# Kernel optimization log

Measured on AMD Instinct MI355X. Metric: run time of the kernel, lower is better.

Reference implementation:

```python
import jax, jax.numpy as jnp
from jax import lax

D_MODEL = 1024
BATCH = 2
SEQ = 16384
DEPTH = 4

GRID_W = 64
CTX_LEN = 256

N_GROUPS = 4
GROUP_W = D_MODEL // N_GROUPS
HEAD_DIM = GROUP_W // 4

SGU_HEADS = 4
SGU_CHUNK = 128
MLSTM_HEADS = 4
MLSTM_CHUNK = 128
QK_CONV = 3
ATT_HEADS = 4
ATT_KV_HEADS = 2
ATT_GROUP = ATT_HEADS // ATT_KV_HEADS
ATT_BLOCK = 128
WINDOW = 128
ROPE_BASE = 10000.0
AXIS_ROT = HEAD_DIM // 2
AXIS_FREQ = AXIS_ROT // 2
POOL_WINDOWS = (2, 4, 8, 16)
POOL_CH = GROUP_W // len(POOL_WINDOWS)
FFN_HIDDEN = -(-(8 * D_MODEL) // (3 * 256)) * 256

EPS = 1e-6

SGU_COLS = 2 * GROUP_W
MLSTM_COLS = 4 * GROUP_W + 4 * MLSTM_HEADS
ATT_Q = ATT_HEADS * HEAD_DIM
ATT_KV = ATT_KV_HEADS * HEAD_DIM
ATT_COLS = ATT_Q + 2 * ATT_KV
POOL_COLS = GROUP_W
OFF_MLSTM = SGU_COLS
OFF_ATT = OFF_MLSTM + MLSTM_COLS
OFF_POOL = OFF_ATT + ATT_COLS
IN_COLS = OFF_POOL + POOL_COLS


F32 = jnp.float32


def rms_norm(x, g):
    xf = x.astype(F32)
    y = xf * lax.rsqrt(jnp.mean(xf * xf, axis=-1, keepdims=True) + EPS)
    return (y * g.astype(F32)).astype(x.dtype)


def layer_norm(x):
    xf = x.astype(F32)
    mu = jnp.mean(xf, axis=-1, keepdims=True)
    xc = xf - mu
    return xc * lax.rsqrt(jnp.mean(xc * xc, axis=-1, keepdims=True) + EPS)


def modulate(h, shift, scale):
    return h * (1 + scale) + shift


def axial_rope_tables(n_tokens):
    rows = n_tokens // GRID_W
    row = jnp.broadcast_to(jnp.arange(rows)[:, None], (rows, GRID_W)).reshape(-1).astype(F32)
    col = jnp.broadcast_to(jnp.arange(GRID_W)[None, :], (rows, GRID_W)).reshape(-1).astype(F32)
    inv = jnp.power(ROPE_BASE, -jnp.arange(AXIS_FREQ, dtype=F32) * 2.0 / AXIS_ROT)
    ar = row[:, None] * inv
    ac = col[:, None] * inv
    ang = jnp.concatenate([ar, ar, ac, ac], axis=-1)
    return jnp.cos(ang), jnp.sin(ang)


def apply_rope(x, cos, sin):
    xs = x.reshape(x.shape[:-1] + (2, 2, AXIS_FREQ))
    rot = jnp.stack([-xs[..., 1, :], xs[..., 0, :]], axis=-2).reshape(x.shape)
    c = cos[None, :, None, :].astype(x.dtype)
    s = sin[None, :, None, :].astype(x.dtype)
    return x * c + rot * s


def spatial_gating(z, w_s, b_s):
    B, N, _ = z.shape
    z = jax.nn.gelu(z)
    u, v = z[..., :GROUP_W], z[..., GROUP_W:]
    nc = N // SGU_CHUNK
    vh = layer_norm(v.reshape(B, nc, SGU_CHUNK, SGU_HEADS, GROUP_W // SGU_HEADS)).astype(z.dtype)
    mixed = jnp.einsum('hts,bnshd->bnthd', w_s, vh) + b_s.T[None, None, :, :, None]
    return u * mixed.reshape(B, N, GROUP_W)


def short_conv(x, w):
    n = x.shape[1]
    p = QK_CONV // 2
    xp = jnp.pad(x, ((0, 0), (p, p), (0, 0)))
    out = xp[:, 0:n] * w[0]
    for j in range(1, QK_CONV):
        out = out + xp[:, j:j + n] * w[j]
    return out


def mlstm_chunk_scan(q, k, v, log_i, log_f, state):
    B, H, N, dh = q.shape
    nc = N // MLSTM_CHUNK

    def chunks(a):
        a = a.reshape((B, H, nc, MLSTM_CHUNK) + a.shape[3:])
        return jnp.moveaxis(a, 2, 0)

    tril = jnp.tril(jnp.ones((MLSTM_CHUNK, MLSTM_CHUNK), dtype=bool))

    def step(carry, xs):
        C, n, m = carry
        qc, kc, vc, li, lf = xs
        b = jnp.cumsum(lf, axis=-1)
        d_ts = jnp.where(tril, b[..., :, None] - b[..., None, :] + li[..., None, :], -jnp.inf)
        m_t = jnp.maximum(b + m[..., None], jnp.max(d_ts, axis=-1))
        inter = jnp.exp(b + m[..., None] - m_t)
        s = jnp.einsum('bhtd,bhsd->bhts', qc, kc) * jnp.exp(d_ts - m_t[..., None])
        num = inter[..., None] * jnp.einsum('bhtd,bhde->bhte', qc, C) + jnp.einsum('bhts,bhse->bhte', s, vc)
        den = inter * jnp.einsum('bhtd,bhd->bht', qc, n) + jnp.sum(s, axis=-1)
        h = num / jnp.maximum(jnp.abs(den), jnp.exp(-m_t))[..., None]
        b_end = b[..., -1]
        g = b_end[..., None] - b + li
        m_new = jnp.maximum(b_end + m, jnp.max(g, axis=-1))
        decay = jnp.exp(b_end + m - m_new)
        w = jnp.exp(g - m_new[..., None])
        C_new = decay[..., None, None] * C + jnp.einsum('bhs,bhsd,bhse->bhde', w, kc, vc)
        n_new = decay[..., None] * n + jnp.einsum('bhs,bhsd->bhd', w, kc)
        return (C_new, n_new, m_new), h

    state, hs = lax.scan(step, state, (chunks(q), chunks(k), chunks(v), chunks(log_i), chunks(log_f)))
    h = jnp.moveaxis(hs, 0, 2).reshape(B, H, N, dh)
    return h, state


def mlstm_prep(z, conv_w, gate_b):
    B, N, _ = z.shape
    G = GROUP_W
    qk = jax.nn.silu(short_conv(z[..., :2 * G], conv_w))

    def heads(a):
        return a.reshape(B, N, MLSTM_HEADS, -1).transpose(0, 2, 1, 3).astype(F32)

    q = heads(qk[..., :G])
    k = heads(qk[..., G:]) * (HEAD_DIM ** -0.5)
    v = heads(z[..., 2 * G:3 * G])
    o = jax.nn.sigmoid(z[..., 3 * G:4 * G])
    gates = (z[..., 4 * G:].astype(F32).reshape(B, N, 4, MLSTM_HEADS) + gate_b.astype(F32)).transpose(2, 0, 3, 1)
    gate_logs = (gates[0], jax.nn.log_sigmoid(gates[1]), gates[2], jax.nn.log_sigmoid(gates[3]))
    return q, k, v, o, gate_logs


def mlstm_directions(q, k, v, gate_logs, state_f, state_b):
    li_f, lf_f, li_b, lf_b = gate_logs
    h_f, st_f = mlstm_chunk_scan(q, k, v, li_f, lf_f, state_f)
    flip = lambda a: jnp.flip(a, axis=2)
    h_b, st_b = mlstm_chunk_scan(flip(q), flip(k), flip(v), flip(li_b), flip(lf_b), state_b)
    return h_f + flip(h_b), st_f, st_b


def mlstm_out(h, o, norm_g):
    B, H, N, dh = h.shape
    hn = layer_norm(h.transpose(0, 2, 1, 3)) * norm_g.astype(F32).reshape(H, dh)
    return hn.reshape(B, N, H * dh).astype(o.dtype) * o


def mlstm_mixer(zx, zc, conv_w, gate_b, norm_g, update_ctx):
    B = zx.shape[0]
    zero = (jnp.zeros((B, MLSTM_HEADS, HEAD_DIM, HEAD_DIM), F32),
            jnp.zeros((B, MLSTM_HEADS, HEAD_DIM), F32),
            jnp.zeros((B, MLSTM_HEADS), F32))
    qc, kc, vc, oc, gc = mlstm_prep(zc, conv_w, gate_b)
    h_c, st_f, st_b = mlstm_directions(qc, kc, vc, gc, zero, zero)
    qx, kx, vx, ox, gx = mlstm_prep(zx, conv_w, gate_b)
    h_x, _, _ = mlstm_directions(qx, kx, vx, gx, st_f, st_b)
    out_x = mlstm_out(h_x, ox, norm_g)
    out_c = mlstm_out(h_c, oc, norm_g) if update_ctx else None
    return out_x, out_c


def band_attention(q, k, v, k_ctx, v_ctx, sink):
    B, N = q.shape[:2]
    L = ATT_BLOCK
    nb = N // L
    scale = HEAD_DIM ** -0.5
    qb = q.reshape(B, nb, L, ATT_KV_HEADS, ATT_GROUP, HEAD_DIM)
    pad = ((0, 0), (L, L), (0, 0), (0, 0))
    kp = jnp.pad(k, pad).reshape(B, nb + 2, L, ATT_KV_HEADS, HEAD_DIM)
    vp = jnp.pad(v, pad).reshape(B, nb + 2, L, ATT_KV_HEADS, HEAD_DIM)
    band = lambda a: jnp.concatenate([a[:, :-2], a[:, 1:-1], a[:, 2:]], axis=2)
    kb, vb = band(kp), band(vp)
    s_loc = jnp.einsum('bnqhgd,bnshd->bnhgqs', qb, kb).astype(F32) * scale
    s_ctx = jnp.einsum('bnqhgd,bchd->bnhgqc', qb, k_ctx).astype(F32) * scale
    qpos = jnp.arange(nb)[:, None] * L + jnp.arange(L)[None, :]
    kpos = (jnp.arange(nb)[:, None] - 1) * L + jnp.arange(3 * L)[None, :]
    valid = (jnp.abs(qpos[:, :, None] - kpos[:, None, :]) <= WINDOW) & ((kpos >= 0) & (kpos < N))[:, None, :]
    s_loc = jnp.where(valid[None, :, None, None], s_loc, -jnp.inf)
    s_sink = jnp.broadcast_to(sink.astype(F32).reshape(ATT_KV_HEADS, ATT_GROUP)[None, None, :, :, None, None],
                              s_loc.shape[:-1] + (1,))
    p = jax.nn.softmax(jnp.concatenate([s_loc, s_ctx, s_sink], axis=-1), axis=-1).astype(v.dtype)
    n_loc = 3 * L
    n_ctx = k_ctx.shape[1]
    o = (jnp.einsum('bnhgqs,bnshd->bnqhgd', p[..., :n_loc], vb)
         + jnp.einsum('bnhgqc,bchd->bnqhgd', p[..., n_loc:n_loc + n_ctx], v_ctx))
    return o.reshape(B, N, ATT_HEADS * HEAD_DIM)


def context_attention(q, k, v, sink):
    B, C = q.shape[:2]
    qg = q.reshape(B, C, ATT_KV_HEADS, ATT_GROUP, HEAD_DIM)
    s = jnp.einsum('bqhgd,bchd->bhgqc', qg, k).astype(F32) * (HEAD_DIM ** -0.5)
    s_sink = jnp.broadcast_to(sink.astype(F32).reshape(ATT_KV_HEADS, ATT_GROUP)[None, :, :, None, None],
                              s.shape[:-1] + (1,))
    p = jax.nn.softmax(jnp.concatenate([s, s_sink], axis=-1), axis=-1)[..., :-1].astype(v.dtype)
    return jnp.einsum('bhgqc,bchd->bqhgd', p, v).reshape(B, C, ATT_HEADS * HEAD_DIM)


def attn_mixer(zx, zc, cos, sin, sink, update_ctx):
    def split(z):
        B, N, _ = z.shape
        q = z[..., :ATT_Q].reshape(B, N, ATT_HEADS, HEAD_DIM)
        k = z[..., ATT_Q:ATT_Q + ATT_KV].reshape(B, N, ATT_KV_HEADS, HEAD_DIM)
        v = z[..., ATT_Q + ATT_KV:].reshape(B, N, ATT_KV_HEADS, HEAD_DIM)
        return q, k, v
    qx, kx, vx = split(zx)
    qc, kc, vc = split(zc)
    out_x = band_attention(apply_rope(qx, cos, sin), apply_rope(kx, cos, sin), vx, kc, vc, sink)
    out_c = context_attention(qc, kc, vc, sink) if update_ctx else None
    return out_x, out_c


def pool_mixer(z, pool_w, pool_scale):
    B, N, _ = z.shape
    zg = z.astype(F32).reshape(B, N, len(POOL_WINDOWS), POOL_CH)
    csum = jnp.concatenate([jnp.zeros((B, 1) + zg.shape[2:], F32), jnp.cumsum(zg, axis=1)], axis=1)
    t = jnp.arange(N)
    means = []
    for gi, w in enumerate(POOL_WINDOWS):
# ... rest of the reference not shown
```

## Files before the change

kernel.hip:

```cpp
#include <hip/hip_runtime.h>
#include <hip/hip_cooperative_groups.h>
#include <cstdio>
namespace cg = cooperative_groups;

#define LAS __attribute__((address_space(3)))
#define DEV __device__ __forceinline__
typedef unsigned short bf16_t;
typedef short bf16x8 __attribute__((ext_vector_type(8)));
typedef float f32x4 __attribute__((ext_vector_type(4)));
typedef unsigned u32x4 __attribute__((ext_vector_type(4)));
typedef unsigned u32x2 __attribute__((ext_vector_type(2)));

constexpr int D = 1024, NB = 2, SEQ = 16384, CTXL = 256, DEPTH = 4;
constexpr int RPB = SEQ + CTXL;
constexpr int MROWS = NB * RPB;
constexpr int NCH = RPB / 128;
constexpr int ZS = 2560;
constexpr int INC = 2320;
constexpr int FH = 2816;
constexpr int ZC_SGU = 0, ZC_MQ = 512, ZC_MK = 768, ZC_MV = 1024, ZC_MO = 1280, ZC_MG = 1536;
constexpr int ZC_AQ = 1552, ZC_AK = 1808, ZC_AV = 1936, ZC_POOL = 2064;
constexpr float EPS = 1e-6f;

constexpr size_t WS_A = 0;
// ... 34 lines not shown
DEV float fgelu(float x) { const float y = 0.7978845608f * (x + 0.044715f * x * x * x); const float t = 1.f - 2.f * __builtin_amdgcn_rcpf(__expf(2.f * y) + 1.f); return 0.5f * x * (1.f + t); }
DEV float logsigmoid(float x) { return fminf(x, 0.f) - log1pf(__expf(-fabsf(x))); }
#define DPPF(idbits, v, ctrl, rmask) __builtin_bit_cast(float, __builtin_amdgcn_update_dpp((int)(idbits), __builtin_bit_cast(int, (v)), (ctrl), (rmask), 0xf, false))
DEV float red4_add(float v) { v += __shfl_xor(v, 16); v += __shfl_xor(v, 32); return v; }
DEV float red4_max(float v) { v = fmaxf(v, __shfl_xor(v, 16)); v = fmaxf(v, __shfl_xor(v, 32)); return v; }
DEV float wave_sum(float v) {
    v += DPPF(0, v, 0x128, 0xf); v += DPPF(0, v, 0x124, 0xf); v += DPPF(0, v, 0x122, 0xf); v += DPPF(0, v, 0x121, 0xf);
    return red4_add(v);
}
DEV float wave_max(float v) {
    v = fmaxf(v, DPPF(0xff800000u, v, 0x128, 0xf)); v = fmaxf(v, DPPF(0xff800000u, v, 0x124, 0xf)); v = fmaxf(v, DPPF(0xff800000u, v, 0x122, 0xf)); v = fmaxf(v, DPPF(0xff800000u, v, 0x121, 0xf));
    return red4_max(v);
}
DEV float wave_scan_add(float v, int lane) {
    (void)lane;
    v += DPPF(0, v, 0x111, 0xf); v += DPPF(0, v, 0x112, 0xf); v += DPPF(0, v, 0x114, 0xf); v += DPPF(0, v, 0x118, 0xf);
    v += DPPF(0, v, 0x142, 0xa); v += DPPF(0, v, 0x143, 0xc);
    return v;
}
DEV float wave_scan_max(float v, int lane) {
    (void)lane;
    v = fmaxf(v, DPPF(0xff800000u, v, 0x111, 0xf)); v = fmaxf(v, DPPF(0xff800000u, v, 0x112, 0xf)); v = fmaxf(v, DPPF(0xff800000u, v, 0x114, 0xf)); v = fmaxf(v, DPPF(0xff800000u, v, 0x118, 0xf));
    v = fmaxf(v, DPPF(0xff800000u, v, 0x142, 0xa)); v = fmaxf(v, DPPF(0xff800000u, v, 0x143, 0xc));
    return v;
}
DEV float cummax_prev(float cm) { return fmaxf(DPPF(0xff800000u, cm, 0x111, 0xf), DPPF(0xff800000u, cm, 0x142, 0xe)); }
typedef short v4s __attribute__((ext_vector_type(4)));
DEV bf16x8 tr_frag(const LAS bf16_t* T, int ld, int k0, int n0, int lane) {
    const int g = lane >> 4, q = (lane & 15) >> 2, p = lane & 3;
    const LAS bf16_t* a0 = T + (k0 + 8 * g + q) * ld + n0 + 4 * p;
    const v4s lo = __builtin_amdgcn_ds_read_tr16_b64_v4i16((LAS v4s*)a0), hi = __builtin_amdgcn_ds_read_tr16_b64_v4i16((LAS v4s*)(a0 + 4 * ld));
    return __builtin_shufflevector(lo, hi, 0, 1, 2, 3, 4, 5, 6, 7);
}
template <int K>
DEV f32x4 mma_nt(const LAS bf16_t* X, int ldx, const LAS bf16_t* Y, int ldy, f32x4 acc, int fr, int fq) {
#pragma unroll
    for (int k0 = 0; k0 < K; k0 += 32) {
        const bf16x8 xf = *(const LAS bf16x8*)(X + fr * ldx + k0 + fq * 8);
        const bf16x8 yf = *(const LAS bf16x8*)(Y + fr * ldy + k0 + fq * 8);
        acc = __builtin_amdgcn_mfma_f32_16x16x32_bf16(yf, xf, acc, 0, 0, 0);
    }
    return acc;
}

namespace pg8 {
constexpr int BM = 256, BK = 64, HALF = 128, HTB = HALF * BK * 2, STAGE_BYTES = 8 * HTB, NXCD = 8, WGM = 8;
DEV int lds_byte(int r, int c) { const int st = (r >> 4) * 2 + (c >> 5), rr = r & 15, cc = c & 31, ob = rr * 64 + cc * 2; return st * 1024 + (ob ^ (((ob >> 9) & 1) << 5)); }
DEV void stage_rc(int b, int& R, int& C) { const int st = b / 1024, sb = b % 1024, swz = sb ^ (((sb >> 9) & 1) << 5); R = (st >> 1) * 16 + swz / 64; C = (st & 1) * 32 + (swz % 64) / 2; }
DEV int perm32(int rho) { const int n = rho >> 4, i = rho & 15; return 8 * (i >> 2) + 4 * n + (i & 3); }
struct Unit { int pm, pn; };
DEV int prow(int pm) { return pm * 256 + 256 + ((pm >> 6) << 8); }
struct Gemm { const bf16_t* A; const bf16_t* Bt; int M, N, K; };
struct StaticOrder {
    int nM, nN, nwg, G, c;
    DEV void init(int M, int N, int G_, int c_) { nM = M / BM; nN = N / BM; nwg = nM * nN; G = G_; c = c_; }
    DEV bool next(int i, Unit& u) const {
        const long L = (long)i * G + c; if (L >= nwg) return false;
        int wgid = (int)L; { const int q = nwg / NXCD, r = nwg % NXCD, xcd = wgid % NXCD, off = wgid / NXCD; wgid = (xcd < r ? xcd * (q + 1) : r * (q + 1) + (xcd - r) * q) + off; }
        const int nig = WGM * nN, gid = wgid / nig, fm = gid * WGM, gsz = (nM - fm) < WGM ? (nM - fm) : WGM;
        u.pm = fm + ((wgid % nig) % gsz); u.pn = (wgid % nig) / gsz; return true;
    }
};
DEV unsigned cvt_pk_bf16(float lo, float hi) { unsigned r; asm volatile("v_cvt_pk_bf16_f32 %0, %1, %2" : "=v"(r) : "v"(lo), "v"(hi)); return r; }
struct EpiBf16 {
    bf16_t* O; int ldc;
    DEV void operator()(const f32x4 (&acc)[2][2][4][2], const Unit& u, int wr, int wc, int fr, int fq) const {
        const int row0 = prow(u.pm) + wr * 64 + fr; const int col0 = u.pn * BM + wc * 32 + 8 * fq;
#pragma unroll
        for (int ai = 0; ai < 2; ++ai)
#pragma unroll
            for (int m = 0; m < 4; ++m) { bf16_t* rowp = O + (size_t)(row0 + ai * HALF + m * 16) * ldc + col0;
#pragma unroll
                for (int bj = 0; bj < 2; ++bj) { const f32x4 v0 = acc[ai][bj][m][0], v1 = acc[ai][bj][m][1];
                    u32x4 w; w.x = cvt_pk_bf16(v0[0], v0[1]); w.y = cvt_pk_bf16(v0[2], v0[3]); w.z = cvt_pk_bf16(v1[0], v1[1]); w.w = cvt_pk_bf16(v1[2], v1[3]);
                    *(u32x4*)(rowp + bj * HALF) = w; } }
    }
};
struct EpiSwiglu {
    bf16_t* O;
    DEV void operator()(const f32x4 (&acc)[2][2][4][2], const Unit& u, int wr, int wc, int fr, int fq) const {
        const int row0 = prow(u.pm) + wr * 64 + fr; const int col0 = u.pn * HALF + wc * 32 + 8 * fq;
#pragma unroll
        for (int ai = 0; ai < 2; ++ai)
#pragma unroll
            for (int m = 0; m < 4; ++m) { bf16_t* rowp = O + (size_t)(row0 + ai * HALF + m * 16) * FH + col0;
                typedef float f32x2 __attribute__((ext_vector_type(2)));
                f32x2 gv[4], uv[4], ev[4], ov[4];
#pragma unroll
                for (int q = 0; q < 4; ++q) { const int n = q >> 1, j = (q & 1) * 2; gv[q] = (f32x2){acc[ai][0][m][n][j], acc[ai][0][m][n][j + 1]}; uv[q] = (f32x2){acc[ai][1][m][n][j], acc[ai][1][m][n][j + 1]}; }
#pragma unroll
                for (int q = 0; q < 4; ++q) { const f32x2 t = gv[q] * -1.44269504089f; ev[q].x = __builtin_amdgcn_exp2f(t.x); ev[q].y = __builtin_amdgcn_exp2f(t.y); }
#pragma unroll
                for (int q = 0; q < 4; ++q) { const f32x2 d = ev[q] + 1.0f; f32x2 r; r.x = __builtin_amdgcn_rcpf(d.x); r.y = __builtin_amdgcn_rcpf(d.y); ov[q] = (gv[q] * r) * uv[q]; }
                float o[8];
#pragma unroll
                for (int q = 0; q < 4; ++q) { o[2 * q] = ov[q].x; o[2 * q + 1] = ov[q].y; }
                u32x4 w; w.x = cvt_pk_bf16(o[0], o[1]); w.y = cvt_pk_bf16(o[2], o[3]); w.z = cvt_pk_bf16(o[4], o[5]); w.w = cvt_pk_bf16(o[6], o[7]);
                *(u32x4*)rowp = w; }
    }
};

template <class Epi>
DEV void gemm_phase(LAS unsigned char* lds, const int tid, const Gemm g, const StaticOrder& S, const Epi& E) {
    const int wid = __builtin_amdgcn_readfirstlane(tid >> 6), lane = tid & 63, wr = wid >> 2, wc = wid & 3, fr = lane & 15, fq = lane >> 4;
    const int K = g.K, nt = K / BK;
    unsigned voffA[2], voffB[2];
#pragma unroll
    for (int i = 0; i < 2; ++i) { int R, C; stage_rc(tid * 16 + i * 8192, R, C); const int Rb = (R & ~31) + perm32(R & 31);
        voffA[i] = (unsigned)(R * K + C) * 2u; voffB[i] = (unsigned)(Rb * K + C) * 2u; }
// ... 41 lines not shown
            const char* a2 = last ? nA : cA + (size_t)(t + 2) * kstep; const char* b2 = last ? nB : cB + (size_t)(t + 2) * kstep;
            const char* a3 = a2 + kstep; const char* b3 = b2 + kstep;
            PG8_LDB(B0, 0, 0); PG8_SCHED; PG8_LDA(At, 0, 0); PG8_STAGE(PG8_SA(1, 1), a1 + hstep, voffA);
            PG8_WAIT_L(8); PG8_BAR; PG8_WAIT_L(0); PG8_MMA(0, 0, At, B0); PG8_BAR; PG8_SCHED;
            PG8_LDB(B1, 0, 1); PG8_STAGE(PG8_SB(0, 0), b2, voffB);
            PG8_BAR; PG8_WAIT_L(0); PG8_MMA(0, 1, At, B1); PG8_BAR;
            PG8_LDA(At, 0, 1); PG8_STAGE(PG8_SA(0, 0), a2, voffA);
            PG8_BAR; PG8_WAIT_L(0); PG8_MMA(1, 0, At, B0); PG8_BAR; PG8_SCHED;
            PG8_STAGE(PG8_SB(0, 1), b2 + hstep, voffB);
            PG8_WAIT_V(6); PG8_BAR; PG8_MMA(1, 1, At, B1); PG8_BAR;
            PG8_LDB(B0, 1, 0); PG8_SCHED; PG8_LDA(At, 1, 0); PG8_STAGE(PG8_SA(0, 1), a2 + hstep, voffA);
            PG8_WAIT_L(8); PG8_BAR; PG8_WAIT_L(0); PG8_MMA(0, 0, At, B0); PG8_BAR; PG8_SCHED;
            PG8_LDB(B1, 1, 1); PG8_STAGE(PG8_SB(1, 0), b3, voffB);
            PG8_BAR; PG8_WAIT_L(0); PG8_MMA(0, 1, At, B1); PG8_BAR;
            PG8_LDA(At, 1, 1); PG8_STAGE(PG8_SA(1, 0), a3, voffA);
            PG8_BAR; PG8_WAIT_L(0); PG8_MMA(1, 0, At, B0); PG8_BAR; PG8_SCHED;
            PG8_STAGE(PG8_SB(1, 1), b3 + hstep, voffB);
            PG8_WAIT_V(6); PG8_BAR; PG8_MMA(1, 1, At, B1); PG8_BAR;
        }
        E(acc, cur, wr, wc, fr, fq);
        if (!has_next) break;
#pragma unroll
        for (int a = 0; a < 2; ++a)
#pragma unroll
            for (int b = 0; b < 2; ++b)
#pragma unroll
                for (int m = 0; m < 4; ++m)
#pragma unroll
                    for (int n = 0; n < 2; ++n) acc[a][b][m][n] = (f32x4){0.f, 0.f, 0.f, 0.f};
        cur = nxt; cA = nA; cB = nB; ++ui;
    }
    PG8_WAIT_V(0);
    if (wr == 0) PG8_BAR;
    PG8_BAR;
#undef PG8_SA
#undef PG8_SB
#undef PG8_STAGE
#undef PG8_LDA
#undef PG8_LDB
#undef PG8_MMA
#undef PG8_WAIT_V
#undef PG8_WAIT_L
#undef PG8_BAR
#undef PG8_SCHED
}
}

struct Args { const float* in[19]; float* out; unsigned char* ws; };
struct Fr {
    const float* in[19]; float* out; unsigned char* ws;
    bf16_t *A, *Y, *Z, *MIX, *H, *XB; float *CL, *NL, *AL, *BE, *MS, *MOD, *CTXR; float* ROPE;
    LAS unsigned char* lds;
    int tid, lane, wave, G, bid;
};
enum { I_X = 0, I_C, I_CTX, I_CCTX, I_WMOD, I_BMOD, I_NORMG, I_WIN, I_WOUT, I_SGUW, I_SGUB, I_CONVW, I_GATEB, I_MNORMG, I_SINK, I_POOLW, I_POOLS, I_WFI, I_WFO };

DEV bf16_t* wt_ptr(const Fr& F, int l, int which) {
    size_t off = WS_W + (size_t)l * SZ_WL;
    if (which >= 1) off += SZ_WIN; if (which >= 2) off += SZ_WOUT; if (which >= 3) off += SZ_WFI;
    return (bf16_t*)(F.ws + off);
}


template <int CH>
DEV void cg_chunk(f32x4 (&acc)[4][4], const bf16_t* ap, const bf16_t* bp, const int (&brow)[4], int K) {
    bf16x8 a[CH][4], b[CH][4];
#pragma unroll
    for (int c = 0; c < CH; ++c)
#pragma unroll
        for (int i = 0; i < 4; ++i) { a[c][i] = *(const bf16x8*)(ap + (size_t)(16 * i) * K + 32 * c); b[c][i] = *(const bf16x8*)(bp + (size_t)brow[i] * K + 32 * c); }
#pragma unroll
    for (int c = 0; c < CH; ++c)
#pragma unroll
        for (int mi = 0; mi < 4; ++mi)
#pragma unroll
            for (int ni = 0; ni < 4; ++ni) acc[mi][ni] = __builtin_amdgcn_mfma_f32_16x16x32_bf16(b[c][ni], a[c][mi], acc[mi][ni], 0, 0, 0);
}
template <int MODE>
DEV void cgemm_tile(const Fr& F, const bf16_t* A, const bf16_t* Bt, int K, int rb, int cb, bf16_t* O, int ldc) {
    LAS float* part = (LAS float*)F.lds;
    const int w = F.wave, fr = F.lane & 15, fq = F.lane >> 4;
    const int arow0 = (rb >> 2) * RPB + (rb & 3) * 64;
    int brow[4];
#pragma unroll
    for (int ni = 0; ni < 4; ++ni) {
        if (MODE == 0) brow[ni] = cb * 64 + ni * 16;
        else { const int j = cb * 32 + (ni & 1) * 16; brow[ni] = (j >> 7) * 256 + (ni >> 1) * 128 + (j & 127); }
    }
    const int kslice = K >> 3, steps = kslice >> 5;
    const bf16_t* ap = A + (size_t)(arow0 + fr) * K + w * kslice + 8 * fq;
    const bf16_t* bp = Bt + (size_t)fr * K + w * kslice + 8 * fq;
    f32x4 acc[4][4];
#pragma unroll
    for (int mi = 0; mi < 4; ++mi)
#pragma unroll
        for (int ni = 0; ni < 4; ++ni) acc[mi][ni] = (f32x4){0.f, 0.f, 0.f, 0.f};
    int s = 0;
    for (; s + 4 <= steps; s += 4) cg_chunk<4>(acc, ap + s * 32, bp + s * 32, brow, K);
    if (steps - s == 3) cg_chunk<3>(acc, ap + s * 32, bp + s * 32, brow, K);
    else if (steps - s == 2) cg_chunk<2>(acc, ap + s * 32, bp + s * 32, brow, K);
    else if (steps - s == 1) cg_chunk<1>(acc, ap + s * 32, bp + s * 32, brow, K);
#pragma unroll
    for (int mi = 0; mi < 4; ++mi)
#pragma unroll
        for (int ni = 0; ni < 4; ++ni) *(LAS f32x4*)(part + (w * 64 + 16 * mi + fr) * 64 + ((16 * ni + 4 * fq) ^ (fr << 2))) = acc[mi][ni];
    __syncthreads();
// ... 31 lines not shown
    }
    __syncthreads();
    { const int p = t >> 3, ks = (t & 7) * 8; float o[8];
#pragma unroll
      for (int i = 0; i < 8; ++i) o[i] = tile[(ks + i) * 65 + p];
      u32x4 w; w.x = pk2(o[0], o[1]); w.y = pk2(o[2], o[3]); w.z = pk2(o[4], o[5]); w.w = pk2(o[6], o[7]);
      *(u32x4*)(dst + (size_t)(p0 + p) * K + kt * 64 + ks) = w; }
    __syncthreads();
}

DEV void prologue_a(const Fr& F) {
    constexpr int T_IN = 40 * 16, T_OUT = 16 * 16, T_FI = 88 * 16, T_FO = 16 * 44, T_L = T_IN + T_OUT + T_FI + T_FO;
    for (int idx = F.bid; idx < DEPTH * T_L; idx += F.G) {
        const int l = idx / T_L; int rem = idx % T_L;
        if (rem < T_IN) { const int pt = rem / 16, kt = rem % 16; wt_tile(F, F.in[I_WIN] + (size_t)l * D * INC, INC, INC, pt * 64, kt, wt_ptr(F, l, 0), D, pt * 64); continue; }
        rem -= T_IN;
        if (rem < T_OUT) { const int pt = rem / 16, kt = rem % 16; wt_tile(F, F.in[I_WOUT] + (size_t)l * D * D, D, D, pt * 64, kt, wt_ptr(F, l, 1), D, pt * 64); continue; }
        rem -= T_OUT;
        if (rem < T_FI) { const int pt = rem / 16, kt = rem % 16; const int p0 = pt * 64, unit = p0 >> 8, within = p0 & 255;
            const int sc0 = within < 128 ? unit * 128 + within : FH + unit * 128 + within - 128;
            wt_tile(F, F.in[I_WFI] + (size_t)l * D * 2 * FH, 2 * FH, 2 * FH, sc0, kt, wt_ptr(F, l, 2), D, p0); continue; }
        rem -= T_FI;
        { const int pt = rem / 44, kt = rem % 44; wt_tile(F, F.in[I_WFO] + (size_t)l * FH * D, D, D, pt * 64, kt, wt_ptr(F, l, 3), FH, pt * 64); }
    }
    {
        LAS float* sv = (LAS float*)F.lds;
        LAS float* red = sv + 3 * 1024;
        for (int i = F.tid; i < 3 * 1024; i += NTHR) { const int v = i >> 10, k = i & 1023; const float c = v < 2 ? F.in[I_C][v * 1024 + k] : F.in[I_CCTX][k]; sv[i] = fsilu(c); }
        __syncthreads();
        for (int idx = F.bid; idx < DEPTH * 96; idx += F.G) {
            const int l = idx / 96, cg_ = idx % 96; const int col = cg_ * 64 + F.lane, ks = F.wave;
            const float* wp = F.in[I_WMOD] + (size_t)l * D * 6144 + (size_t)(ks * 128) * 6144 + col;
            float a0 = 0.f, a1 = 0.f, a2 = 0.f;
#pragma unroll 8
            for (int k = 0; k < 128; ++k) { const float w = wp[(size_t)k * 6144]; const int kk = ks * 128 + k; a0 += sv[kk] * w; a1 += sv[1024 + kk] * w; a2 += sv[2048 + kk] * w; }
            red[(ks * 3 + 0) * 64 + F.lane] = a0; red[(ks * 3 + 1) * 64 + F.lane] = a1; red[(ks * 3 + 2) * 64 + F.lane] = a2;
            __syncthreads();
            if (F.tid < 192) { const int v = F.tid >> 6, cc = F.tid & 63; float s = 0.f;
#pragma unroll
                for (int w = 0; w < 8; ++w) s += red[(w * 3 + v) * 64 + cc];
                const int c2 = cg_ * 64 + cc; F.MOD[((size_t)l * 3 + v) * 6144 + c2] = s + F.in[I_BMOD][l * 6144 + c2]; }
            __syncthreads();
        }
    }
    for (int i = F.bid * NTHR + F.tid; i < 256 * 16; i += F.G * NTHR) {
        const int pos = i >> 4, fi = i & 15; const float inv = powf(10000.f, -(float)fi * 2.0f / 32.0f); const float ang = (float)pos * inv;
        float s, c; sincosf(ang, &s, &c); F.ROPE[2 * i] = c; F.ROPE[2 * i + 1] = s;
    }
}

struct RowPass { const bf16_t* Y; const float* xs_lat; const float* xs_ctx; bool out_f32; const float* gate; const float* gy; const float* gn; const float* sh; const float* sc; bool writeA; bool skip_ctx; };
template <bool SRCF32>
DEV void rowpass(const Fr& F, const RowPass& P) {
    const int gw = F.bid * 8 + F.wave, nw = F.G * 8;
    const int rb = (int)(((long)gw * MROWS) / nw), re = (int)(((long)(gw + 1) * MROWS) / nw);
    const int c0 = F.lane * 4;
    int curv = -1;
    f32x4 gg[4], gs[4], shv[4];
#pragma unroll
    for (int q = 0; q < 4; ++q) { gg[q] = (f32x4){0.f, 0.f, 0.f, 0.f}; gs[q] = gg[q]; shv[q] = gg[q]; }
    f32x4 xc[4], xn[4], xl[4]; u32x2 yc[4], yn[4], yl[4], bc[4], bn[4], bl[4];
#define RP_LOAD(r_, x_, y_, b_x) do { \
        if (SRCF32) { const int b_ = (r_) / RPB, p_ = (r_) % RPB; const bool ic_ = p_ < CTXL; \
            const float* sp_ = ic_ ? P.xs_ctx + (size_t)(b_ * CTXL + p_) * D : P.xs_lat + (size_t)(b_ * SEQ + p_ - CTXL) * D; \
            _Pragma("unroll") for (int q = 0; q < 4; ++q) x_[q] = *(const f32x4*)(sp_ + q * 256 + c0); } \
        else { _Pragma("unroll") for (int q = 0; q < 4; ++q) b_x[q] = *(const u32x2*)(F.XB + (size_t)(r_) * D + q * 256 + c0); } \
        if (P.Y) { _Pragma("unroll") for (int q = 0; q < 4; ++q) y_[q] = *(const u32x2*)(P.Y + (size_t)(r_) * D + q * 256 + c0); } } while (0)
#pragma unroll
    for (int q = 0; q < 4; ++q) { yc[q] = (u32x2){0u, 0u}; yn[q] = yc[q]; yl[q] = yc[q]; bc[q] = yc[q]; bn[q] = yc[q]; bl[q] = yc[q]; xc[q] = (f32x4){0.f, 0.f, 0.f, 0.f}; xn[q] = xc[q]; xl[q] = xc[q]; }
    if (rb < re) RP_LOAD(rb, xc, yc, bc);
    if (rb + 1 < re) RP_LOAD(rb + 1, xn, yn, bn);
    for (int r = rb; r < re; ++r) {
        if (r + 2 < re) RP_LOAD(r + 2, xl, yl, bl);
        const int b = r / RPB, p = r % RPB; const bool isctx = p < CTXL; const int v = isctx ? 2 : b;
        if (!(isctx && P.skip_ctx)) {
            if (v != curv) { curv = v;
#pragma unroll
                for (int q = 0; q < 4; ++q) { const int col = q * 256 + c0;
                    if (P.Y) { const f32x4 g = *(const f32x4*)(P.gate + v * 6144 + col), gy = *(const f32x4*)(P.gy + col); gg[q] = g * gy; }
                    if (P.writeA) { const f32x4 gn = *(const f32x4*)(P.gn + col), sc = *(const f32x4*)(P.sc + v * 6144 + col); gs[q] = gn * (sc + 1.f); shv[q] = *(const f32x4*)(P.sh + v * 6144 + col); } } }
            f32x4 x[4];
#pragma unroll
            for (int q = 0; q < 4; ++q) { if (SRCF32) x[q] = xc[q]; else { float f[4]; unpack4(bc[q], f); x[q] = (f32x4){f[0], f[1], f[2], f[3]}; } }
            if (P.Y) {
                float y[16]; float ss = 0.f;
#pragma unroll
                for (int q = 0; q < 4; ++q) unpack4(yc[q], y + 4 * q);
#pragma unroll
                for (int i = 0; i < 16; ++i) ss += y[i] * y[i];
                ss = wave_sum(ss); const float rstd = rsqrtf(ss * (1.f / D) + EPS);
#pragma unroll
                for (int q = 0; q < 4; ++q) {
#pragma unroll
                    for (int jj = 0; jj < 4; ++jj) x[q][jj] += gg[q][jj] * (y[4 * q + jj] * rstd); }
                if (P.out_f32) { float* dst = F.out + (size_t)(b * SEQ + p - CTXL) * D;
#pragma unroll
                    for (int q = 0; q < 4; ++q) *(f32x4*)(dst + q * 256 + c0) = x[q]; }
                else {
#pragma unroll
                    for (int q = 0; q < 4; ++q) { u32x2 w; w.x = pk2(x[q][0], x[q][1]); w.y = pk2(x[q][2], x[q][3]); *(u32x2*)(F.XB + (size_t)r * D + q * 256 + c0) = w;
                        float f[4]; unpack4(w, f); x[q] = (f32x4){f[0], f[1], f[2], f[3]}; } }
            }
            if (P.writeA) {
                float ss = 0.f;
#pragma unroll
                for (int q = 0; q < 4; ++q)
#pragma unroll
                    for (int jj = 0; jj < 4; ++jj) ss += x[q][jj] * x[q][jj];
                ss = wave_sum(ss); const float rstd = rsqrtf(ss * (1.f / D) + EPS);
#pragma unroll
                for (int q = 0; q < 4; ++q) { float o[4];
#pragma unroll
                    for (int jj = 0; jj < 4; ++jj) o[jj] = x[q][jj] * rstd * gs[q][jj] + shv[q][jj];
                    u32x2 w; w.x = pk2(o[0], o[1]); w.y = pk2(o[2], o[3]); *(u32x2*)(F.A + (size_t)r * D + q * 256 + c0) = w; }
            }
        }
#pragma unroll
        for (int q = 0; q < 4; ++q) { xc[q] = xn[q]; yc[q] = yn[q]; xn[q] = xl[q]; yn[q] = yl[q]; bc[q] = bn[q]; bn[q] = bl[q]; }
    }
#undef RP_LOAD
}

struct SguPre { u32x4 v0, v1; u32x2 up[4]; float bias; };
DEV void sgu_prefetch(const Fr& F, int l, int it, SguPre& P) {
    const int b = it / 520, ch = (it >> 2) % NCH, h = it & 3; const int row0 = b * RPB + ch * 128;
    const int tid = F.tid, w = F.wave, fr = F.lane & 15, fq = F.lane >> 4;
    const int t = tid >> 2, part = tid & 3; const bf16_t* zp = F.Z + (size_t)(row0 + t) * ZS + ZC_SGU + 256 + h * 64 + part * 16;
    P.v0 = *(const u32x4*)zp; P.v1 = *(const u32x4*)(zp + 8);
#pragma unroll
    for (int nt = 0; nt < 4; ++nt) P.up[nt] = *(const u32x2*)(F.Z + (size_t)(row0 + 16 * w + fr) * ZS + ZC_SGU + h * 64 + 16 * nt + 4 * fq);
    P.bias = F.in[I_SGUB][(l * 4 + h) * 128 + 16 * w + fr];
}
DEV void sgu_phase(const Fr& F, int l, int it0) {
    LAS bf16_t* Ws = (LAS bf16_t*)F.lds;
    LAS bf16_t* Vh = Ws + 128 * 136;
    const int tid = F.tid, w = F.wave, fr = F.lane & 15, fq = F.lane >> 4;
    int it = it0; while (it < 1040 && (l + 1 == DEPTH && (it >> 2) % NCH < 2)) it += F.G;
    if (it >= 1040) return;
    int h = -1;
    SguPre P; sgu_prefetch(F, l, it, P);
    while (it < 1040) {
        if ((it & 3) != h) { h = it & 3; const float* W = F.in[I_SGUW] + (size_t)(l * 4 + h) * 128 * 128;
#pragma unroll
          for (int i = 0; i < 8; ++i) { const int idx = tid + NTHR * i; const int t = idx >> 5, s4 = (idx & 31) * 4; const f32x4 v = *(const f32x4*)(W + idx * 4);
              u32x2 o; o.x = pk2(v[0], v[1]); o.y = pk2(v[2], v[3]); *(LAS u32x2*)(Ws + t * 136 + s4) = o; } }
        int nx = it + F.G; while (nx < 1040 && (l + 1 == DEPTH && (nx >> 2) % NCH < 2)) nx += F.G;
        const int b = it / 520, ch = (it >> 2) % NCH; const int row0 = b * RPB + ch * 128;
        { const int t = tid >> 2, part = tid & 3;
          float x[16]; unpack8(P.v0, x); unpack8(P.v1, x + 8);
          float s = 0.f;
#pragma unroll
          for (int i = 0; i < 16; ++i) { x[i] = fgelu(x[i]); s += x[i]; }
          s += __shfl_xor(s, 1); s += __shfl_xor(s, 2); const float mu = s * (1.f / 64.f);
          float q = 0.f;
#pragma unroll
          for (int i = 0; i < 16; ++i) { x[i] -= mu; q += x[i] * x[i]; }
          q += __shfl_xor(q, 1); q += __shfl_xor(q, 2); const float rstd = rsqrtf(q * (1.f / 64.f) + EPS);
#pragma unroll
          for (int i = 0; i < 16; i += 2) *(LAS unsigned*)(Vh + t * 72 + part * 16 + i) = pk2(x[i] * rstd, x[i + 1] * rstd); }
        u32x2 up[4];
#pragma unroll
        for (int nt = 0; nt < 4; ++nt) up[nt] = P.up[nt];
        const float bias = P.bias;
        __syncthreads();
        if (nx < 1040) sgu_prefetch(F, l, nx, P);
        f32x4 acc[4];
#pragma unroll
        for (int nt = 0; nt < 4; ++nt) { acc[nt] = (f32x4){0.f, 0.f, 0.f, 0.f};
#pragma unroll
            for (int k0 = 0; k0 < 128; k0 += 32) { const bf16x8 xf = *(const LAS bf16x8*)(Ws + (16 * w + fr) * 136 + k0 + fq * 8); const bf16x8 yf = tr_frag(Vh, 72, k0, 16 * nt, F.lane);
                acc[nt] = __builtin_amdgcn_mfma_f32_16x16x32_bf16(yf, xf, acc[nt], 0, 0, 0); } }
        { const int t = 16 * w + fr;
// ... 380 lines not shown
        const float rd = 1.f / fmaxf(fabsf(den), em);
        __builtin_amdgcn_wave_barrier();
        f32x4 acc[4];
#pragma unroll
        for (int n2 = 0; n2 < 4; ++n2) { acc[n2] = mma_nt<64>(Qs + 16 * w * 72, 72, CT + (dir * 64 + 16 * n2) * 72, 72, (f32x4){0.f, 0.f, 0.f, 0.f}, fr, fq); acc[n2] *= inter; }
#pragma unroll
        for (int c = 0; c < 4; ++c) { if (dir ? (c >= (w >> 1)) : (c <= (w >> 1))) {
            const bf16x8 pf = *(const LAS bf16x8*)(Pw + fr * 136 + 32 * c + 8 * fq);
#pragma unroll
            for (int n2 = 0; n2 < 4; ++n2) acc[n2] = __builtin_amdgcn_mfma_f32_16x16x32_bf16(tr_frag(Vs, 72, 32 * c, 16 * n2, lane), pf, acc[n2], 0, 0, 0); } }
#pragma unroll
        for (int n2 = 0; n2 < 4; ++n2) hs[n2] += acc[n2] * rd;
        __builtin_amdgcn_wave_barrier();
    }
    { float s = 0.f;
#pragma unroll
      for (int n2 = 0; n2 < 4; ++n2)
#pragma unroll
          for (int j = 0; j < 4; ++j) s += hs[n2][j];
      s += __shfl_xor(s, 16); s += __shfl_xor(s, 32); const float mu = s * (1.f / 64.f);
      float q = 0.f;
#pragma unroll
      for (int n2 = 0; n2 < 4; ++n2)
#pragma unroll
          for (int j = 0; j < 4; ++j) { hs[n2][j] -= mu; q += hs[n2][j] * hs[n2][j]; }
      q += __shfl_xor(q, 16); q += __shfl_xor(q, 32); const float rstd = rsqrtf(q * (1.f / 64.f) + EPS);
#pragma unroll
      for (int n2 = 0; n2 < 4; ++n2) { const int e0 = 16 * n2 + 4 * fq; const f32x4 ng = ngp[n2];
          float og[4]; unpack4(ogp[n2], og);
          float o[4];
#pragma unroll
          for (int j = 0; j < 4; ++j) o[j] = hs[n2][j] * rstd * ng[j] * fsigmoid(og[j]);
          u32x2 wv; wv.x = pk2(o[0], o[1]); wv.y = pk2(o[2], o[3]); *(u32x2*)(F.MIX + (size_t)(row0 + t) * D + 256 + h * 64 + e0) = wv; } }
    __syncthreads();
}


#define XB_TMO      128
#define XB_XCNT(j)  (256  + 64 * (j))
#define XB_XSUB(j)  (1280 + 64 * (j))
#define XB_XGEN(j)  (2304 + 64 * (j))
#define XB_TOP      3328
#define XB_TOPGEN   3392
#define XCD_BAR_WORDS 3456
#define XB_SPIN_CAP (1u << 22)
DEV unsigned xb_ld(unsigned* p)              { return __hip_atomic_load(p, __ATOMIC_RELAXED, __HIP_MEMORY_SCOPE_AGENT); }
DEV unsigned xb_add(unsigned* p, unsigned v) { return __hip_atomic_fetch_add(p, v, __ATOMIC_RELAXED, __HIP_MEMORY_SCOPE_AGENT); }
DEV unsigned xb_xcc_id() { return (unsigned)__builtin_amdgcn_s_getreg((3 << 11) | 20) & 0xFu; }
#define XB_SPIN(cond, bar) do { unsigned _sp = 0; while (cond) { __builtin_amdgcn_s_sleep(1); \
    if ((++_sp & 255u) == 0u) { if (xb_ld(&(bar)[XB_TMO])) break; if (_sp > XB_SPIN_CAP) { atomicAdd(&(bar)[XB_TMO], 1u); break; } } } } while (0)
struct XcdBarrier { unsigned* bar; unsigned x; volatile LAS unsigned* st; };
DEV XcdBarrier xcd_barrier_post(unsigned* bar, volatile LAS unsigned* st) {
    XcdBarrier b; b.bar = bar; b.x = xb_xcc_id(); b.st = st;
    if (threadIdx.x == 0) (void)xb_add(&bar[XB_XCNT(b.x)], 1u);
    return b;
}
DEV void xcd_barrier_complete(unsigned* bar, unsigned x, unsigned& nloc, unsigned& nx) {
    const unsigned G = gridDim.x * gridDim.y * gridDim.z;
    unsigned sum, cnt, mine, sp = 0u;
    for (;;) {
        sum = 0u; cnt = 0u; mine = 0u;
#pragma unroll
        for (unsigned j = 0; j < 16; ++j) { const unsigned c = xb_ld(&bar[XB_XCNT(j)]); sum += c; cnt += (c > 0u) ? 1u : 0u; mine = (j == x) ? c : mine; }
        if (sum == G) break;
        __builtin_amdgcn_s_sleep(1);
        if ((++sp & 255u) == 0u) { if (xb_ld(&bar[XB_TMO])) break; if (sp > XB_SPIN_CAP) { atomicAdd(&bar[XB_TMO], 1u); break; } }
    }
    nloc = mine > 0u ? mine : 1u; nx = cnt > 0u ? cnt : 1u;
}
DEV void xcd_barrier(const XcdBarrier& b) {
    asm volatile("s_waitcnt vmcnt(0)" ::: "memory");
    __syncthreads();
    if (threadIdx.x == 0) {
        unsigned* bar = b.bar;
        __builtin_amdgcn_s_waitcnt(0);
        unsigned nloc = b.st[0], nx = b.st[1];
        if (nloc == 0u) { xcd_barrier_complete(bar, b.x, nloc, nx); b.st[0] = nloc; b.st[1] = nx; }
        const unsigned old = xb_add(&bar[XB_XSUB(b.x)], 1u);
        const unsigned gen = old / nloc;
        if (old + 1u == (gen + 1u) * nloc) {
            __builtin_amdgcn_fence(__ATOMIC_RELEASE, "agent");
            asm volatile("s_waitcnt vmcnt(0)" ::: "memory");
            const unsigned og = xb_add(&bar[XB_TOP], 1u);
            const unsigned tg = og / nx;
            if (og + 1u == (tg + 1u) * nx) xb_add(&bar[XB_TOPGEN], 1u);
            else XB_SPIN(xb_ld(&bar[XB_TOPGEN]) == tg, bar);
            __builtin_amdgcn_fence(__ATOMIC_ACQUIRE, "agent");
            xb_add(&bar[XB_XGEN(b.x)], 1u);
            asm volatile("s_waitcnt vmcnt(0)" ::: "memory");
        } else {
            XB_SPIN(xb_ld(&bar[XB_XGEN(b.x)]) == gen, bar);
            __builtin_amdgcn_fence(__ATOMIC_ACQUIRE, "agent");
            asm volatile("s_waitcnt vmcnt(0)" ::: "memory");
        }
    }
    __syncthreads();
}

#define CG_LOOP(NCB, CALL) do { if (F.G == 256) { const int xcd_ = F.bid & 7; for (int it2 = F.bid >> 3; ; it2 += 32) { const int cb = xcd_ + 8 * (it2 >> 3); if (cb >= (NCB)) break; const int rb = it2 & 7; CALL; } } \
        else { for (int it = F.bid; it < 8 * (NCB); it += F.G) { const int rb = it / (NCB), cb = it % (NCB); CALL; } } } while (0)
#define RETID() do { int t_ = threadIdx.x; asm volatile("" : "+v"(t_)); F.tid = t_; F.lane = t_ & 63; F.wave = __builtin_amdgcn_readfirstlane(t_ >> 6); } while (0)
__global__ void __launch_bounds__(NTHR, 2) fwd_megakernel(Args args) {
    extern __shared__ __attribute__((aligned(16))) unsigned char lds_raw[];
    cg::grid_group grid = cg::this_grid();
    Fr F;
#pragma unroll
    for (int i = 0; i < 19; ++i) F.in[i] = args.in[i];
    F.out = args.out; F.ws = args.ws;
    F.A = (bf16_t*)(F.ws + WS_A); F.Y = (bf16_t*)(F.ws + WS_Z); F.XB = (bf16_t*)(F.ws + WS_Y);     F.Z = (bf16_t*)(F.ws + WS_Z); F.MIX = (bf16_t*)(F.ws + WS_MIX); F.H = (bf16_t*)(F.ws + WS_H);
    F.CL = (float*)(F.ws + WS_CL); F.NL = (float*)(F.ws + WS_NL); F.AL = (float*)(F.ws + WS_SC); F.BE = F.AL + 16 * NCH; F.MS = F.BE + 16 * NCH;
    F.MOD = (float*)(F.ws + WS_MOD); F.CTXR = (float*)(F.ws + WS_CTXR); F.ROPE = (float*)(F.ws + WS_ROPE);
    F.lds = (LAS unsigned char*)lds_raw;
    RETID(); F.G = gridDim.x; F.bid = blockIdx.x;
    volatile LAS unsigned* xst = (volatile LAS unsigned*)(F.lds + 131072);
    if (F.tid < 4) xst[F.tid] = 0u;
    __syncthreads();
    const XcdBarrier xbar = xcd_barrier_post((unsigned*)(F.ws + WS_BAR), xst);

    prologue_a(F);
    grid.sync(); RETID();
    { RowPass P{nullptr, F.in[I_X], F.in[I_CTX], false, nullptr, nullptr, F.in[I_NORMG], F.MOD, F.MOD + 1024, true, false}; rowpass<true>(F, P); }
    xcd_barrier(xbar); RETID();

    for (int l = 0; l < DEPTH; ++l) {
        const float* MODl = F.MOD + (size_t)l * 3 * 6144; const float* ng = F.in[I_NORMG] + l * 4 * D;
        { pg8::Gemm g{F.A, wt_ptr(F, l, 0), NB * SEQ, ZS, D}; pg8::StaticOrder S; S.init(NB * SEQ, ZS, F.G, F.bid); pg8::EpiBf16 E{F.Z, ZS}; pg8::gemm_phase(F.lds, F.tid, g, S, E); }
        RETID();
        CG_LOOP(37, cgemm_tile<0>(F, F.A, wt_ptr(F, l, 0), D, rb, cb, F.Z, ZS));
        xcd_barrier(xbar); RETID();
        for (int it = F.bid; it < 1040; it += F.G) ml_local_item(F, l, it / 520, (it >> 2) % NCH, it & 3);
        RETID();
        sgu_phase(F, l, (F.bid + 16 * F.G - 1040) % F.G);
        RETID();
        for (int it = (F.bid + 16 * F.G - 2080) % F.G; it < 8; it += F.G) { if (l + 1 == DEPTH) continue; attn_item(F, l, it >> 2, (it >> 1) & 1, it & 1, true); }
        xcd_barrier(xbar); RETID();
        ml_scan(F);
        RETID();
        { unsigned* qctr = (unsigned*)(F.ws + WS_BAR) + XCD_BAR_WORDS + 16 * l; volatile LAS unsigned* qs = (volatile LAS unsigned*)(F.lds + 131072 + 64);
          for (;;) { __syncthreads(); if (F.tid == 0) qs[0] = atomicAdd(qctr, 1u); __syncthreads(); const int it = (int)qs[0]; if (it >= 512 + 384) break;
              if (it < 512) attn_item(F, l, it >> 8, (it >> 1) & 127, it & 1, false);
              else pool_phase(F, l, it - 512, 4096); } }
        xcd_barrier(xbar); RETID();
        { int it = F.bid; while (it < 1040 && (l + 1 == DEPTH && (it >> 2) % NCH < 2)) it += F.G;
          if (it < 1040) { MoPre P; ml_out_prefetch(F, l, it, P);
              while (it < 1040) { int nx = it + F.G; while (nx < 1040 && (l + 1 == DEPTH && (nx >> 2) % NCH < 2)) nx += F.G;
                  ml_out_item(F, l, it, P, nx < 1040 ? nx : -1); it = nx; } } }
        RETID();
        if (F.bid >= 16) pool_phase(F, l, 384 + F.bid - 16, F.G - 16);
        xcd_barrier(xbar); RETID();
        { pg8::Gemm g{F.MIX, wt_ptr(F, l, 1), NB * SEQ, D, D}; pg8::StaticOrder S; S.init(NB * SEQ, D, F.G, F.bid); pg8::EpiBf16 E{F.Y, D}; pg8::gemm_phase(F.lds, F.tid, g, S, E); }
        RETID();
        if (l + 1 < DEPTH) CG_LOOP(16, cgemm_tile<0>(F, F.MIX, wt_ptr(F, l, 1), D, rb, cb, F.Y, D));
        xcd_barrier(xbar); RETID();
        { RowPass P{F.Y, F.in[I_X], F.in[I_CTX], false, MODl + 2048, ng + D, ng + 2 * D, MODl + 3072, MODl + 4096, true, l + 1 == DEPTH}; if (l == 0) rowpass<true>(F, P); else rowpass<false>(F, P); }
        xcd_barrier(xbar); RETID();
        { pg8::Gemm g{F.A, wt_ptr(F, l, 2), NB * SEQ, 2 * FH, D}; pg8::StaticOrder S; S.init(NB * SEQ, 2 * FH, F.G, F.bid); pg8::EpiSwiglu E{F.H}; pg8::gemm_phase(F.lds, F.tid, g, S, E); }
        RETID();
        if (l + 1 < DEPTH) CG_LOOP(88, cgemm_tile<1>(F, F.A, wt_ptr(F, l, 2), D, rb, cb, F.H, FH));
        xcd_barrier(xbar); RETID();
        { pg8::Gemm g{F.H, wt_ptr(F, l, 3), NB * SEQ, D, FH}; pg8::StaticOrder S; S.init(NB * SEQ, D, F.G, F.bid); pg8::EpiBf16 E{F.A, D}; pg8::gemm_phase(F.lds, F.tid, g, S, E); }
        RETID();
        if (l + 1 < DEPTH) CG_LOOP(16, cgemm_tile<0>(F, F.H, wt_ptr(F, l, 3), FH, rb, cb, F.A, D));
        xcd_barrier(xbar); RETID();
        { const bool lastl = (l == DEPTH - 1); const float* MODn = MODl + (lastl ? 0 : 3 * 6144); const float* ngn = ng + (lastl ? 0 : 4 * D);
          RowPass P{F.A, nullptr, nullptr, lastl, MODl + 5120, ng + 3 * D, ngn, MODn, MODn + 1024, !lastl, lastl}; rowpass<false>(F, P); }
        if (l + 1 < DEPTH) xcd_barrier(xbar); RETID();
    }
}

extern "C" void kernel_launch(void* const* d_in, const int* in_sizes, int n_in, void* d_out, int out_size, void* d_ws, size_t ws_size, hipStream_t stream) {
    static int grid = 0;
    if (grid == 0) {
        if (n_in != 19 || ws_size < WS_END) { fprintf(stderr, "kernel_launch: need 19 inputs and >= %zu bytes of workspace (got %d, %zu)\n", (size_t)WS_END, n_in, ws_size); grid = -1; return; }
        int dev = 0, cus = 0, per_cu = 0;
        hipGetDevice(&dev); hipDeviceGetAttribute(&cus, hipDeviceAttributeMultiprocessorCount, dev);
        if (hipFuncSetAttribute((const void*)fwd_megakernel, hipFuncAttributeMaxDynamicSharedMemorySize, LDS_BYTES) != hipSuccess) { fprintf(stderr, "kernel_launch: hipFuncSetAttribute failed\n"); grid = -1; return; }
        if (hipOccupancyMaxActiveBlocksPerMultiprocessor(&per_cu, (const void*)fwd_megakernel, NTHR, LDS_BYTES) != hipSuccess || per_cu < 1) { fprintf(stderr, "kernel_launch: occupancy query gives %d\n", per_cu); per_cu = 1; }
        (void)hipGetLastError();
        grid = cus;
    }
    if (grid < 0) return;
    if (hipMemsetAsync((char*)d_ws + WS_BAR, 0, 16384, stream) != hipSuccess) { fprintf(stderr, "kernel_launch: memset failed\n"); return; }
    Args a{};
    for (int i = 0; i < 19; ++i) a.in[i] = (const float*)d_in[i];
    a.out = (float*)d_out; a.ws = (unsigned char*)d_ws;
    void* kargs[] = {&a};
    hipError_t e = hipLaunchCooperativeKernel((const void*)fwd_megakernel, dim3(grid), dim3(NTHR), kargs, LDS_BYTES, stream);
    if (e != hipSuccess) fprintf(stderr, "cooperative launch failed: %s (grid %d)\n", hipGetErrorString(e), grid);
}
```

Measured before the change: 4.618 ms.

## Partition row blocks per XCD and replace grid barriers with XCD-local barriers

When the grid is 256 blocks spread evenly over 8 XCDs, each XCD gets a fixed slice of rows. Each block gets a rank within its XCD from the barrier post counter. GEMM tile order, context GEMM loops and row passes are remapped so that everything from the out-projection to the FFN stays inside that row slice. This lets the seams between those phases use a barrier over only the 32 blocks of one XCD instead of a full cross-XCD barrier. It removes global sync latency and improves L2 locality per XCD, at the cost of fixed static load balance and extra barrier-counter logic.

```diff
diff --git a/kernel.hip b/kernel.hip
--- a/kernel.hip
+++ b/kernel.hip
@@ -110,9 +110,11 @@
 DEV int prow(int pm) { return pm * 256 + 256 + ((pm >> 6) << 8); }
 struct Gemm { const bf16_t* A; const bf16_t* Bt; int M, N, K; };
 struct StaticOrder {
-    int nM, nN, nwg, G, c;
-    DEV void init(int M, int N, int G_, int c_) { nM = M / BM; nN = N / BM; nwg = nM * nN; G = G_; c = c_; }
+    int nM, nN, nwg, G, c, px, xq, rk;
+    DEV void init(int M, int N, int G_, int c_) { nM = M / BM; nN = N / BM; nwg = nM * nN; G = G_; c = c_; px = 0; xq = 0; rk = 0; }
+    DEV void part(int px_, int xq_, int rk_) { px = px_; xq = xq_; rk = rk_; }
     DEV bool next(int i, Unit& u) const {
+        if (px) { const int j = i * 32 + rk; if (j >= 16 * nN) return false; const int g4 = j / (4 * nN), t = j - g4 * 4 * nN; u.pm = 16 * xq + 4 * g4 + (t & 3); u.pn = t >> 2; return true; }
         const long L = (long)i * G + c; if (L >= nwg) return false;
         int wgid = (int)L; { const int q = nwg / NXCD, r = nwg % NXCD, xcd = wgid % NXCD, off = wgid / NXCD; wgid = (xcd < r ? xcd * (q + 1) : r * (q + 1) + (xcd - r) * q) + off; }
         const int nig = WGM * nN, gid = wgid / nig, fm = gid * WGM, gsz = (nM - fm) < WGM ? (nM - fm) : WGM;
@@ -260,6 +262,7 @@
     bf16_t *A, *Y, *Z, *MIX, *H, *XB; float *CL, *NL, *AL, *BE, *MS, *MOD, *CTXR; float* ROPE;
     LAS unsigned char* lds;
     int tid, lane, wave, G, bid;
+    int px, xq, rk;
 };
 enum { I_X = 0, I_C, I_CTX, I_CCTX, I_WMOD, I_BMOD, I_NORMG, I_WIN, I_WOUT, I_SGUW, I_SGUB, I_CONVW, I_GATEB, I_MNORMG, I_SINK, I_POOLW, I_POOLS, I_WFI, I_WFO };
 
@@ -397,9 +400,13 @@
 struct RowPass { const bf16_t* Y; const float* xs_lat; const float* xs_ctx; bool out_f32; const float* gate; const float* gy; const float* gn; const float* sh; const float* sc; bool writeA; bool skip_ctx; };
 template <bool SRCF32>
 DEV void rowpass(const Fr& F, const RowPass& P) {
-    const int gw = F.bid * 8 + F.wave, nw = F.G * 8;
-    const int rb = (int)(((long)gw * MROWS) / nw), re = (int)(((long)(gw + 1) * MROWS) / nw);
     const int c0 = F.lane * 4;
+  for (int seg = 0; seg < (F.px ? 2 : 1); ++seg) {
+    int rb, re;
+    if (!F.px) { const int gw = F.bid * 8 + F.wave, nw = F.G * 8; rb = (int)(((long)gw * MROWS) / nw); re = (int)(((long)(gw + 1) * MROWS) / nw); }
+    else if (seg == 0) { rb = pg8::prow(16 * F.xq) + 128 * F.rk + 16 * F.wave; re = rb + 16; }
+    else { rb = (F.xq >> 2) * RPB + (F.xq & 3) * 64 + 2 * F.rk + F.wave; re = (F.wave < 2) ? rb + 1 : rb; }
+
     int curv = -1;
     f32x4 gg[4], gs[4], shv[4];
 #pragma unroll
@@ -463,6 +470,7 @@
 #pragma unroll
         for (int q = 0; q < 4; ++q) { xc[q] = xn[q]; yc[q] = yn[q]; xn[q] = xl[q]; yn[q] = yl[q]; bc[q] = bn[q]; bn[q] = bl[q]; }
     }
+  }
 #undef RP_LOAD
 }
 
@@ -949,7 +957,7 @@
 struct XcdBarrier { unsigned* bar; unsigned x; volatile LAS unsigned* st; };
 DEV XcdBarrier xcd_barrier_post(unsigned* bar, volatile LAS unsigned* st) {
     XcdBarrier b; b.bar = bar; b.x = xb_xcc_id(); b.st = st;
-    if (threadIdx.x == 0) (void)xb_add(&bar[XB_XCNT(b.x)], 1u);
+    if (threadIdx.x == 0) st[2] = xb_add(&bar[XB_XCNT(b.x)], 1u);
     return b;
 }
 DEV void xcd_barrier_complete(unsigned* bar, unsigned x, unsigned& nloc, unsigned& nx) {
@@ -994,8 +1002,25 @@
     __syncthreads();
 }
 
-#define CG_LOOP(NCB, CALL) do { if (F.G == 256) { const int xcd_ = F.bid & 7; for (int it2 = F.bid >> 3; ; it2 += 32) { const int cb = xcd_ + 8 * (it2 >> 3); if (cb >= (NCB)) break; const int rb = it2 & 7; CALL; } } \
+
+#define XB_LSUB(j) (3584 + 64 * (j))
+DEV void xcd_local_barrier(const XcdBarrier& b) {
+    asm volatile("s_waitcnt vmcnt(0)" ::: "memory");
+    __syncthreads();
+    if (threadIdx.x == 0) {
+        unsigned* c = b.bar + XB_LSUB(b.x);
+        __builtin_amdgcn_s_waitcnt(0);
+        const unsigned old = xb_add(c, 1u); const unsigned target = (old / 32u + 1u) * 32u;
+        XB_SPIN(xb_ld(c) < target, b.bar);
+        __builtin_amdgcn_fence(__ATOMIC_ACQUIRE, "agent");
+        asm volatile("s_waitcnt vmcnt(0)" ::: "memory");
+    }
+    __syncthreads();
+}
+
+#define CG_LOOP(NCB, CALL) do { if (F.px) { const int rb = F.xq; for (int cb = F.rk; cb < (NCB); cb += 32) { CALL; } } else if (F.G == 256) { const int xcd_ = F.bid & 7; for (int it2 = F.bid >> 3; ; it2 += 32) { const int cb = xcd_ + 8 * (it2 >> 3); if (cb >= (NCB)) break; const int rb = it2 & 7; CALL; } } \
         else { for (int it = F.bid; it < 8 * (NCB); it += F.G) { const int rb = it / (NCB), cb = it % (NCB); CALL; } } } while (0)
+#define SEAM_LOCAL() do { if (F.px) xcd_local_barrier(xbar); else xcd_barrier(xbar); RETID(); } while (0)
 #define RETID() do { int t_ = threadIdx.x; asm volatile("" : "+v"(t_)); F.tid = t_; F.lane = t_ & 63; F.wave = __builtin_amdgcn_readfirstlane(t_ >> 6); } while (0)
 __global__ void __launch_bounds__(NTHR, 2) fwd_megakernel(Args args) {
     extern __shared__ __attribute__((aligned(16))) unsigned char lds_raw[];
@@ -1014,14 +1039,19 @@
     __syncthreads();
     const XcdBarrier xbar = xcd_barrier_post((unsigned*)(F.ws + WS_BAR), xst);
 
+    F.px = 0; F.xq = (int)xbar.x; F.rk = 0;
     prologue_a(F);
     grid.sync(); RETID();
+    { if (F.tid == 0) { unsigned* bw = (unsigned*)(F.ws + WS_BAR); unsigned ok = (F.G == 256) ? 1u : 0u;
+          for (unsigned j = 0; j < 16; ++j) { const unsigned cj = xb_ld(&bw[XB_XCNT(j)]); if (cj != (j < 8 ? 32u : 0u)) ok = 0u; }
+          xst[3] = ok; }
+      __syncthreads(); F.px = (int)xst[3]; F.rk = (int)xst[2]; }
     { RowPass P{nullptr, F.in[I_X], F.in[I_CTX], false, nullptr, nullptr, F.in[I_NORMG], F.MOD, F.MOD + 1024, true, false}; rowpass<true>(F, P); }
     xcd_barrier(xbar); RETID();
 
     for (int l = 0; l < DEPTH; ++l) {
         const float* MODl = F.MOD + (size_t)l * 3 * 6144; const float* ng = F.in[I_NORMG] + l * 4 * D;
-        { pg8::Gemm g{F.A, wt_ptr(F, l, 0), NB * SEQ, ZS, D}; pg8::StaticOrder S; S.init(NB * SEQ, ZS, F.G, F.bid); pg8::EpiBf16 E{F.Z, ZS}; pg8::gemm_phase(F.lds, F.tid, g, S, E); }
+        { pg8::Gemm g{F.A, wt_ptr(F, l, 0), NB * SEQ, ZS, D}; pg8::StaticOrder S; S.init(NB * SEQ, ZS, F.G, F.bid); S.part(F.px, F.xq, F.rk); pg8::EpiBf16 E{F.Z, ZS}; pg8::gemm_phase(F.lds, F.tid, g, S, E); }
         RETID();
         CG_LOOP(37, cgemm_tile<0>(F, F.A, wt_ptr(F, l, 0), D, rb, cb, F.Z, ZS));
         xcd_barrier(xbar); RETID();
@@ -1045,23 +1075,23 @@
         RETID();
         if (F.bid >= 16) pool_phase(F, l, 384 + F.bid - 16, F.G - 16);
         xcd_barrier(xbar); RETID();
-        { pg8::Gemm g{F.MIX, wt_ptr(F, l, 1), NB * SEQ, D, D}; pg8::StaticOrder S; S.init(NB * SEQ, D, F.G, F.bid); pg8::EpiBf16 E{F.Y, D}; pg8::gemm_phase(F.lds, F.tid, g, S, E); }
+        { pg8::Gemm g{F.MIX, wt_ptr(F, l, 1), NB * SEQ, D, D}; pg8::StaticOrder S; S.init(NB * SEQ, D, F.G, F.bid); S.part(F.px, F.xq, F.rk); pg8::EpiBf16 E{F.Y, D}; pg8::gemm_phase(F.lds, F.tid, g, S, E); }
         RETID();
         if (l + 1 < DEPTH) CG_LOOP(16, cgemm_tile<0>(F, F.MIX, wt_ptr(F, l, 1), D, rb, cb, F.Y, D));
-        xcd_barrier(xbar); RETID();
+        SEAM_LOCAL();
         { RowPass P{F.Y, F.in[I_X], F.in[I_CTX], false, MODl + 2048, ng + D, ng + 2 * D, MODl + 3072, MODl + 4096, true, l + 1 == DEPTH}; if (l == 0) rowpass<true>(F, P); else rowpass<false>(F, P); }
-        xcd_barrier(xbar); RETID();
-        { pg8::Gemm g{F.A, wt_ptr(F, l, 2), NB * SEQ, 2 * FH, D}; pg8::StaticOrder S; S.init(NB * SEQ, 2 * FH, F.G, F.bid); pg8::EpiSwiglu E{F.H}; pg8::gemm_phase(F.lds, F.tid, g, S, E); }
+        SEAM_LOCAL();
+        { pg8::Gemm g{F.A, wt_ptr(F, l, 2), NB * SEQ, 2 * FH, D}; pg8::StaticOrder S; S.init(NB * SEQ, 2 * FH, F.G, F.bid); S.part(F.px, F.xq, F.rk); pg8::EpiSwiglu E{F.H}; pg8::gemm_phase(F.lds, F.tid, g, S, E); }
         RETID();
         if (l + 1 < DEPTH) CG_LOOP(88, cgemm_tile<1>(F, F.A, wt_ptr(F, l, 2), D, rb, cb, F.H, FH));
-        xcd_barrier(xbar); RETID();
-        { pg8::Gemm g{F.H, wt_ptr(F, l, 3), NB * SEQ, D, FH}; pg8::StaticOrder S; S.init(NB * SEQ, D, F.G, F.bid); pg8::EpiBf16 E{F.A, D}; pg8::gemm_phase(F.lds, F.tid, g, S, E); }
+        SEAM_LOCAL();
+        { pg8::Gemm g{F.H, wt_ptr(F, l, 3), NB * SEQ, D, FH}; pg8::StaticOrder S; S.init(NB * SEQ, D, F.G, F.bid); S.part(F.px, F.xq, F.rk); pg8::EpiBf16 E{F.A, D}; pg8::gemm_phase(F.lds, F.tid, g, S, E); }
         RETID();
         if (l + 1 < DEPTH) CG_LOOP(16, cgemm_tile<0>(F, F.H, wt_ptr(F, l, 3), FH, rb, cb, F.A, D));
-        xcd_barrier(xbar); RETID();
+        SEAM_LOCAL();
         { const bool lastl = (l == DEPTH - 1); const float* MODn = MODl + (lastl ? 0 : 3 * 6144); const float* ngn = ng + (lastl ? 0 : 4 * D);
           RowPass P{F.A, nullptr, nullptr, lastl, MODl + 5120, ng + 3 * D, ngn, MODn, MODn + 1024, !lastl, lastl}; rowpass<false>(F, P); }
-        if (l + 1 < DEPTH) xcd_barrier(xbar); RETID();
+        if (l + 1 < DEPTH) SEAM_LOCAL();
     }
 }
 
```

Result: no change. 4.563 ms (-1.2%).
